# Performance work log

Hardware: AMD Instinct MI355X
Metric: run time of the kernel (lower is better)

## Reference

```python
import math
import jax, jax.numpy as jnp
from jax import lax

D_MODEL = 1024
BATCH = 8
SEQ = 8192
DEPTH = 2

GRID_W = 64
CTX_LEN = 256
MIX_WIDTH = D_MODEL
F_WIDTH = D_MODEL // 4
F_GROUPS = 4
F_GROUP_DIM = F_WIDTH // F_GROUPS
ATT_WIDTH = D_MODEL // 2
ATT_HEADS = 4
V_DIM = ATT_WIDTH // ATT_HEADS
QK_DIM = V_DIM // 2
ATT_SCALE = QK_DIM ** -0.5
Q_BLOCK = 128
ROPE_HALF = QK_DIM // 2
ROPE_FREQS = ROPE_HALF // 2
ROPE_BASE = 10000.0
LRU_WIDTH = D_MODEL // 4
LRU_BLOCKS = 4
LRU_BLOCK_DIM = LRU_WIDTH // LRU_BLOCKS
LRU_C = 8.0
CONV_W = 4
CONV_LEFT = (CONV_W - 1) // 2
Q_OFF = F_WIDTH
K_OFF = Q_OFF + ATT_HEADS * 2 * QK_DIM
V_OFF = K_OFF + ATT_HEADS * 2 * QK_DIM
Y_OFF = V_OFF + ATT_WIDTH
R_OFF = Y_OFF + LRU_WIDTH
IN_WIDTH = R_OFF + LRU_WIDTH
N_GROUPS = 4
EXPERTS_PER_GROUP = 8
N_EXPERTS = N_GROUPS * EXPERTS_PER_GROUP
TOP_K = 2
D_EXPERT = D_MODEL // 2
MOE_BLOCK = 256
N_MOD = 6
EPS = 1e-6


def _rms(x, g):
    xf = x.astype(jnp.float32)
    y = xf * lax.rsqrt(jnp.mean(xf * xf, axis=-1, keepdims=True) + EPS)
    return (y * g.astype(jnp.float32)).astype(x.dtype)


def _modulation(cond, w, b):
    m = jax.nn.silu(cond) @ w + b
    return [m[:, None, i * D_MODEL:(i + 1) * D_MODEL] for i in range(N_MOD)]


def _adaln(x, g, shift, scale):
    return _rms(x, g) * (1 + scale) + shift


def _fourier_mix(u):
    B, T, _ = u.shape
    z = u.astype(jnp.float32).reshape(B, T, F_GROUPS, F_GROUP_DIM)
    y = jnp.fft.fft2(z, axes=(1, 3), norm='ortho').real
    return y.reshape(B, T, F_WIDTH).astype(u.dtype)


def _rope_axis(x, ang):
    cos = jnp.cos(ang)[None, :, None, None, :]
    sin = jnp.sin(ang)[None, :, None, None, :]
    x1, x2 = x[..., :ROPE_FREQS], x[..., ROPE_FREQS:]
    return jnp.concatenate([x1 * cos - x2 * sin, x2 * cos + x1 * sin], axis=-1)


def _rope2d(x, ang_row, ang_col):
    y = jnp.concatenate([_rope_axis(x[..., :ROPE_HALF], ang_row),
                         _rope_axis(x[..., ROPE_HALF:], ang_col)], axis=-1)
    return y.astype(x.dtype)


def _diff_attend(q, k, v, lam):
    s = jnp.einsum('bqhmd,bkhmd->bhmqk', q, k).astype(jnp.float32) * ATT_SCALE
    p = jax.nn.softmax(s, axis=-1)
    a = p[:, :, 0] - lam * p[:, :, 1]
    return jnp.einsum('bhqk,bkhd->bqhd', a.astype(v.dtype), v)


def _diff_head_out(o, subln_g, lam_init):
    B, T = o.shape[0], o.shape[1]
    return (_rms(o, subln_g) * (1 - lam_init)).reshape(B, T, ATT_WIDTH)


def _dwconv_centred(x, w, b):
    T = x.shape[1]
    xp = jnp.pad(x, ((0, 0), (CONV_LEFT, CONV_W - 1 - CONV_LEFT), (0, 0)))
    out = b
    for k in range(CONV_W):
        out = out + xp[:, k:k + T] * w[k]
    return out


def _rglru_coeffs(xr, w_a, b_a, w_x, b_x, lam):
    B, T, _ = xr.shape
    xg = xr.reshape(B, T, LRU_BLOCKS, LRU_BLOCK_DIM)
    r = jax.nn.sigmoid(jnp.einsum('btgi,gio->btgo', xg, w_a).reshape(B, T, LRU_WIDTH) + b_a)
    i = jax.nn.sigmoid(jnp.einsum('btgi,gio->btgo', xg, w_x).reshape(B, T, LRU_WIDTH) + b_x)
    log_a = -LRU_C * r.astype(jnp.float32) * jax.nn.softplus(-lam.astype(jnp.float32))
    a = jnp.exp(log_a)
    bt = jnp.sqrt(-jnp.expm1(2.0 * log_a)) * (i * xr).astype(jnp.float32)
    return a, bt


def _scan_combine(left, right):
    a_l, b_l = left
    a_r, b_r = right
    return a_l * a_r, a_r * b_l + b_r


def _linear_scan(a, b, h0, reverse):
    if h0 is not None:
        idx = -1 if reverse else 0
        b = b.at[:, idx].add(a[:, idx] * h0)
    _, h = lax.associative_scan(_scan_combine, (a, b), reverse=reverse, axis=1)
    return h


def _mixer(hx, hc, p, lam_init, need_ctx):
    B, S, _ = hx.shape
    ux = hx @ p['w_in']
    uc = hc @ p['w_in']

    def split_qkv(u):
        T = u.shape[1]
        q = _rms(u[..., Q_OFF:K_OFF].reshape(B, T, ATT_HEADS, 2, QK_DIM), p['q_norm_g'])
        k = _rms(u[..., K_OFF:V_OFF].reshape(B, T, ATT_HEADS, 2, QK_DIM), p['k_norm_g'])
        v = u[..., V_OFF:Y_OFF].reshape(B, T, ATT_HEADS, V_DIM)
        return q, k, v

    qx, kx, vx = split_qkv(ux)
    qc, kc, vc = split_qkv(uc)
    rows_n = S // GRID_W
    row = jnp.repeat(jnp.arange(rows_n, dtype=jnp.float32), GRID_W)
    col = jnp.tile(jnp.arange(GRID_W, dtype=jnp.float32), rows_n)
    freqs = ROPE_BASE ** (-jnp.arange(ROPE_FREQS, dtype=jnp.float32) / ROPE_FREQS)
    ang_r = row[:, None] * freqs
    ang_c = col[:, None] * freqs
    qx = _rope2d(qx, ang_r, ang_c)
    kx = _rope2d(kx, ang_r, ang_c)
    lam = (jnp.exp(jnp.sum(p['lq1'] * p['lk1']).astype(jnp.float32))
           - jnp.exp(jnp.sum(p['lq2'] * p['lk2']).astype(jnp.float32)) + lam_init)
    k_all = jnp.concatenate([kc, kx], axis=1)
    v_all = jnp.concatenate([vc, vx], axis=1)
    nb = S // Q_BLOCK
    qb = qx.reshape(B, nb, Q_BLOCK, ATT_HEADS, 2, QK_DIM).transpose(1, 0, 2, 3, 4, 5)
    ob = lax.map(lambda qq: _diff_attend(qq, k_all, v_all, lam), qb)
    att_x = _diff_head_out(ob.transpose(1, 0, 2, 3, 4).reshape(B, S, ATT_HEADS, V_DIM),
                           p['subln_g'], lam_init)

    def coeffs(xr, d):
        return _rglru_coeffs(xr, p['gate_a_w'][d], p['gate_a_b'][d], p['gate_x_w'][d],
                             p['gate_x_b'][d], p['lru_lambda'][d])

    xr_c = _dwconv_centred(uc[..., R_OFF:], p['conv_w'], p['conv_b'])
    xr_x = _dwconv_centred(ux[..., R_OFF:], p['conv_w'], p['conv_b'])
    a, bt = coeffs(xr_c, 0)
    hc_f = _linear_scan(a, bt, None, False)
    a, bt = coeffs(xr_c, 1)
    hc_b = _linear_scan(a, bt, None, True)
    a, bt = coeffs(xr_x, 0)
    hx_f = _linear_scan(a, bt, hc_f[:, -1], False)
    a, bt = coeffs(xr_x, 1)
    hx_b = _linear_scan(a, bt, hc_b[:, 0], True)
    rec_x = (jax.nn.gelu(ux[..., Y_OFF:R_OFF]).astype(jnp.float32) * (hx_f + hx_b)).astype(hx.dtype)

    y_x = jnp.concatenate([_fourier_mix(ux[..., :F_WIDTH]), att_x, rec_x], axis=-1) @ p['w_out']
    if not need_ctx:
        return y_x, None
    att_c = _diff_head_out(_diff_attend(qc, kc, vc, lam), p['subln_g'], lam_init)
    rec_c = (jax.nn.gelu(uc[..., Y_OFF:R_OFF]).astype(jnp.float32) * (hc_f + hc_b)).astype(hc.dtype)
    y_c = jnp.concatenate([_fourier_mix(uc[..., :F_WIDTH]), att_c, rec_c], axis=-1) @ p['w_out']
    return y_x, y_c


def _hier_moe(xt, w_group, b_group, w_router, b_router, w1, w3, w2):
    N, D = xt.shape
    gp = jax.nn.softmax((xt @ w_group).astype(jnp.float32) + b_group, axis=-1)
    g_idx = jnp.argmax(gp, axis=-1).astype(jnp.int32)
    p_g = jnp.take_along_axis(gp, g_idx[:, None], axis=1)
    el = (xt @ w_router).astype(jnp.float32) + b_router
    cols = g_idx[:, None] * EXPERTS_PER_GROUP + jnp.arange(EXPERTS_PER_GROUP, dtype=jnp.int32)[None]
    el_g = jnp.take_along_axis(el, cols, axis=1)
    top_v, top_i = lax.top_k(el_g, TOP_K)
    wts = jax.nn.softmax(top_v, axis=-1) * p_g
    eid = g_idx[:, None] * EXPERTS_PER_GROUP + top_i.astype(jnp.int32)

    A = N * TOP_K
    eid_f = eid.reshape(A)
    tok_f = jnp.repeat(jnp.arange(N, dtype=jnp.int32), TOP_K)
    w_f = wts.reshape(A)
    order = jnp.argsort(eid_f)
    se, st, sw = eid_f[order], tok_f[order], w_f[order]
    counts = jnp.zeros((N_EXPERTS,), jnp.int32).at[eid_f].add(1)
    starts = jnp.cumsum(counts) - counts
    padded = (counts + MOE_BLOCK - 1) // MOE_BLOCK * MOE_BLOCK
    pends = jnp.cumsum(padded)
    pstarts = pends - padded
    dest = pstarts[se] + jnp.arange(A, dtype=jnp.int32) - starts[se]
    n_blocks = -(-A // MOE_BLOCK) + N_EXPERTS
    P = n_blocks * MOE_BLOCK
    slot_tok = jnp.full((P,), N, jnp.int32).at[dest].set(st)
    slot_w = jnp.zeros((P,), jnp.float32).at[dest].set(sw)
    block_exp = jnp.minimum(jnp.searchsorted(pends, jnp.arange(n_blocks, dtype=jnp.int32) * MOE_BLOCK,
                                             side='right'), N_EXPERTS - 1).astype(jnp.int32)
    xpad = jnp.concatenate([xt, jnp.zeros((1, D), xt.dtype)], axis=0)

    def body(acc, blk):
        e, toks, ws = blk
        xb = xpad[toks]
        hb = jax.nn.silu(xb @ w1[e]) * (xb @ w3[e])
        yb = (hb @ w2[e]) * ws[:, None].astype(xb.dtype)
        return acc.at[toks].add(yb), None

    acc, _ = lax.scan(body, jnp.zeros((N + 1, D), xt.dtype),
                      (block_exp, slot_tok.reshape(n_blocks, MOE_BLOCK), slot_w.reshape(n_blocks, MOE_BLOCK)))
    return acc[:N]


def setup_inputs(seed: int = 0) -> dict:
    key = jax.random.key(seed)
    ks = jax.random.split(key, 32)
    L, D = DEPTH, D_MODEL

    def nrm(k, shape, s):
        return jax.random.normal(k, shape, jnp.float32) * s

    u = jax.random.uniform(ks[22], (L, 2, LRU_WIDTH), jnp.float32, minval=0.9, maxval=0.999)
    s_lru = u ** (1.0 / LRU_C)
    return {
        'x': nrm(ks[0], (BATCH, SEQ, D), 1.0),
        'c': nrm(ks[1], (BATCH, D), 1.0),
        'ctx': nrm(ks[2], (BATCH, CTX_LEN, D), 1.0),
        'c_ctx': nrm(ks[3], (D,), 1.0),
        'w_mod': nrm(ks[4], (L, D, N_MOD * D), 0.5 * D ** -0.5),
        'b_mod': nrm(ks[5], (L, N_MOD * D), 0.01),
        'norm1_g': 1.0 + nrm(ks[6], (L, D), 0.02),
        'norm2_g': 1.0 + nrm(ks[7], (L, D), 0.02),
        'w_in': nrm(ks[8], (L, D, IN_WIDTH), D ** -0.5),
        'q_norm_g': 1.0 + nrm(ks[9], (L, QK_DIM), 0.02),
        'k_norm_g': 1.0 + nrm(ks[10], (L, QK_DIM), 0.02),
        'lambda_q1': nrm(ks[11], (L, QK_DIM), 0.1),
        'lambda_k1': nrm(ks[12], (L, QK_DIM), 0.1),
        'lambda_q2': nrm(ks[13], (L, QK_DIM), 0.1),
        'lambda_k2': nrm(ks[14], (L, QK_DIM), 0.1),
        'subln_g': 1.0 + nrm(ks[15], (L, V_DIM), 0.02),
        'conv_w': nrm(ks[16], (L, CONV_W, LRU_WIDTH), CONV_W ** -0.5),
        'conv_b': nrm(ks[17], (L, LRU_WIDTH), 0.01),
        'gate_a_w': nrm(ks[18], (L, 2, LRU_BLOCKS, LRU_BLOCK_DIM, LRU_BLOCK_DIM), LRU_BLOCK_DIM ** -0.5),
        'gate_a_b': nrm(ks[19], (L, 2, LRU_WIDTH), 0.01),
        'gate_x_w': nrm(ks[20], (L, 2, LRU_BLOCKS, LRU_BLOCK_DIM, LRU_BLOCK_DIM), LRU_BLOCK_DIM ** -0.5),
        'gate_x_b': nrm(ks[21], (L, 2, LRU_WIDTH), 0.01),
        'lru_lambda': jnp.log(s_lru) - jnp.log1p(-s_lru),
        'w_out': nrm(ks[23], (L, MIX_WIDTH, D), MIX_WIDTH ** -0.5),
        'w_group': nrm(ks[24], (L, D, N_GROUPS), D ** -0.5),
        'b_group': nrm(ks[25], (L, N_GROUPS), 0.01),
# ... rest of the reference not shown
```

## Files before the change

kernel.hip:

```cpp
#include <hip/hip_runtime.h>
#include <hip/hip_cooperative_groups.h>
#include <cstdio>
namespace cg = cooperative_groups;

typedef _Float16 half_t;
typedef _Float16 h8 __attribute__((ext_vector_type(8)));
typedef _Float16 h4 __attribute__((ext_vector_type(4)));
typedef __fp16 fp16x2 __attribute__((ext_vector_type(2)));
typedef unsigned u4 __attribute__((ext_vector_type(4)));
typedef float f4 __attribute__((ext_vector_type(4)));
typedef float f16v __attribute__((ext_vector_type(16)));
#define DI __device__ __forceinline__
__device__ __forceinline__ int tid_opaque() { int t = threadIdx.x; asm volatile("" : "+v"(t)); return t; }
#define TIDX tid_opaque()

constexpr int D = 1024, NB_ = 8, SEQ = 8192, CL = 256;
constexpr int TC = NB_ * CL;
constexpr int TX = NB_ * SEQ;
constexpr int TA = TC + TX;
constexpr int KV = CL + SEQ;
constexpr int NIN = 2560;
constexpr int LCAP = 2 * TA;
constexpr float EPS = 1e-6f;

// ... 269 lines not shown
    const float* xm = (row < TC ? P.xcbuf + (size_t)row * D : P.out + (size_t)(row - TC) * D) + fq * 8;
    float ss = 0.f;
#pragma unroll 16
    for (int kk = 0; kk < 32; kk++) {
      const float4 a = *(const float4*)(xm + kk * 32), b = *(const float4*)(xm + kk * 32 + 4);
      ss += a.x * a.x + a.y * a.y + a.z * a.z + a.w * a.w + b.x * b.x + b.y * b.y + b.z * b.z + b.w * b.w;
    }
    ss += shx(ss, 16); ss += shx(ss, 32);
    const float rstd = rsqrtf(ss * (1.f / 1024.f) + EPS);
    const float* sh = P.mod + (size_t)(l * 9 + n) * 6144 + 3 * 1024 + fq * 8; const float* sc = sh + 1024;
    f4 acc[3];
#pragma unroll
    for (int i = 0; i < 3; i++) acc[i] = (f4){0.f, 0.f, 0.f, 0.f};
    half_t* hxo = P.hx + (size_t)row * D + fq * 8;
#pragma unroll 4
    for (int kk = 0; kk < 32; kk++) {
      const int k0 = kk * 32;
      float x[8], g[8], s1[8], s0[8];
      *(float4*)&x[0] = *(const float4*)(xm + k0); *(float4*)&x[4] = *(const float4*)(xm + k0 + 4);
      *(float4*)&g[0] = *(const float4*)(gam + fq * 8 + k0); *(float4*)&g[4] = *(const float4*)(gam + fq * 8 + k0 + 4);
      *(float4*)&s1[0] = *(const float4*)(sc + k0); *(float4*)&s1[4] = *(const float4*)(sc + k0 + 4);
      *(float4*)&s0[0] = *(const float4*)(sh + k0); *(float4*)&s0[4] = *(const float4*)(sh + k0 + 4);
      h8 hi, lo;
#pragma unroll
      for (int i = 0; i < 8; i++) {
        float v = x[i] * rstd * g[i] * (1.f + s1[i]) + s0[i];
        hi[i] = (half_t)v; lo[i] = (half_t)(v - (float)hi[i]);
      }
      *(h8*)(hxo + k0) = hi;
#pragma unroll
      for (int n3 = 0; n3 < 3; n3++) {
        h8 bh = *(const h8*)(Whi + (size_t)(n3 * 16 + fr) * 1024 + k0 + fq * 8);
        h8 bl = *(const h8*)(Wlo + (size_t)(n3 * 16 + fr) * 1024 + k0 + fq * 8);
        acc[n3] = mfma16(hi, bh, acc[n3]); acc[n3] = mfma16(lo, bh, acc[n3]); acc[n3] = mfma16(hi, bl, acc[n3]);
      }
    }
    __builtin_amdgcn_wave_barrier();
#pragma unroll
    for (int n3 = 0; n3 < 3; n3++)
#pragma unroll
      for (int j = 0; j < 4; j++) lg[(fq * 4 + j) * 48 + n3 * 16 + fr] = acc[n3][j];
    __builtin_amdgcn_wave_barrier();
    if (lane < 16) {
      const int r = r0 + lane;
      const float* L = lg + lane * 48;
      float gl[4]; int gi = 0;
#pragma unroll
      for (int j = 0; j < 4; j++) gl[j] = L[j] + P.b_group[l * 4 + j];
      float gm = gl[0];
#pragma unroll
      for (int j = 1; j < 4; j++) if (gl[j] > gm) { gm = gl[j]; gi = j; }
      float gs = 0.f;
#pragma unroll
      for (int j = 0; j < 4; j++) gs += expf(gl[j] - gm);
      const float pg = 1.f / gs;
      float el[8];
#pragma unroll
      for (int j = 0; j < 8; j++) el[j] = L[4 + gi * 8 + j] + P.b_router[l * 32 + gi * 8 + j];
      int i0 = 0; float v0 = el[0];
#pragma unroll
      for (int j = 1; j < 8; j++) if (el[j] > v0) { v0 = el[j]; i0 = j; }
      int i1 = -1; float v1 = -3.0e38f;
#pragma unroll
      for (int j = 0; j < 8; j++) if (j != i0 && el[j] > v1) { v1 = el[j]; i1 = j; }
      const float ex = expf(v1 - v0);
      const float w0 = pg / (1.f + ex), w1 = pg * ex / (1.f + ex);
      const int e0 = gi * 8 + i0, e1 = gi * 8 + i1;
      int p0 = atomicAdd(&P.cnt[l * 32 + e0], 1); P.list[(size_t)e0 * LCAP + p0] = 2 * r;
      int p1 = atomicAdd(&P.cnt[l * 32 + e1], 1); P.list[(size_t)e1 * LCAP + p1] = 2 * r + 1;
      P.tokW[2 * r] = w0; P.tokW[2 * r + 1] = w1;
    }
    __builtin_amdgcn_wave_barrier();
  }
}

DI h8 lds128(unsigned a) { h8 r; asm volatile("ds_read_b128 %0, %1" : "=v"(r) : "v"(a)); return r; }
DI void tie(h8& x) { asm volatile("" : "+v"(x)); }
DI unsigned lds_addr(const void* p) { return (unsigned)(size_t)p; }
#define WAIT_LGKM(n) asm volatile("s_waitcnt lgkmcnt(" #n ")" ::: "memory")
DI void raw_barrier() { asm volatile("" ::: "memory"); __builtin_amdgcn_s_barrier(); asm volatile("" ::: "memory"); }
DI void slot_rc(int i, int& row, int& coff) { int s = i * 256 + TIDX; row = s >> 3; coff = ((s & 7) ^ ((row >> 1) & 7)) * 8; }

template <class AF, class BF>
DI void gemm256(AF aptr, BF bptr, int nk, char* smem, f4 (&acc)[8][4]) {
  const int tid = TIDX, lane = tid & 63, wave = tid >> 6, fr = lane & 15, fq = lane >> 4, wr = wave >> 1, wc = wave & 1;
#pragma unroll
  for (int m = 0; m < 8; m++)
#pragma unroll
    for (int n = 0; n < 4; n++) acc[m][n] = (f4){0.f, 0.f, 0.f, 0.f};
  auto issue = [&](int kt, int st) {
    char* d = smem + st * 49152 + tid * 16;
#pragma unroll
    for (int i = 0; i < 8; i++) glds16(aptr(i) + kt * 64, d + i * 4096);
#pragma unroll
    for (int i = 0; i < 4; i++) glds16(bptr(i) + kt * 64, d + 32768 + i * 4096);
  };
  const unsigned sw = (unsigned)((fq ^ (fr >> 1)) << 4);
  const unsigned offA = (wr * 128 + fr) * 128 + sw, offB = 32768 + (wc * 64 + fr) * 128 + sw;
  const unsigned sbase = lds_addr(smem);
  issue(0, 0);
  if (nk > 1) issue(1, 1);
  int st = 0;
#pragma unroll 1
  for (int kt = 0; kt < nk; kt++) {
    if (kt + 1 < nk) asm volatile("s_waitcnt vmcnt(12)" ::: "memory"); else wait_vm0();
    raw_barrier();
    if (kt + 2 < nk) issue(kt + 2, st == 0 ? 2 : st - 1);
    const unsigned base = sbase + st * 49152;
    st = st == 2 ? 0 : st + 1;
    h8 a0[8], b0[4], a1[8], b1[4];
#pragma unroll
    for (int m = 0; m < 8; m++) a0[m] = lds128(base + offA + m * 2048);
#pragma unroll
    for (int n = 0; n < 4; n++) b0[n] = lds128(base + offB + n * 2048);
#pragma unroll
    for (int m = 0; m < 8; m++) a1[m] = lds128(base + (offA ^ 64) + m * 2048);
#pragma unroll
    for (int n = 0; n < 4; n++) b1[n] = lds128(base + (offB ^ 64) + n * 2048);
    WAIT_LGKM(12);
#pragma unroll
    for (int m = 0; m < 8; m++) tie(a0[m]);
#pragma unroll
    for (int n = 0; n < 4; n++) tie(b0[n]);
#pragma unroll
    for (int m = 0; m < 8; m++)
#pragma unroll
      for (int n = 0; n < 4; n++) acc[m][n] = mfma16(a0[m], b0[n], acc[m][n]);
    WAIT_LGKM(0);
#pragma unroll
    for (int m = 0; m < 8; m++) tie(a1[m]);
#pragma unroll
    for (int n = 0; n < 4; n++) tie(b1[n]);
#pragma unroll
    for (int m = 0; m < 8; m++)
#pragma unroll
      for (int n = 0; n < 4; n++) acc[m][n] = mfma16(a1[m], b1[n], acc[m][n]);
  }
  raw_barrier();
}
DI bool xcd_tile(int it, int MT, int NT, int& mt, int& nt) {
  const int x = blockIdx.x & 7, j = blockIdx.x >> 3;
  const int nsn = NT >> 2, nsm = (MT + 7) >> 3;
  const int s = x + 8 * it;
  if (s >= nsm * nsn) return false;
  const int sm = s / nsn, sn = s % nsn;
  mt = sm * 8 + (j >> 2); nt = sn * 4 + (j & 3);
  return true;
}
DI int slot_col() { int t = TIDX; return ((t & 7) ^ ((t >> 4) & 7)) * 8; }

DI float dpp_row_sum(float v) {
  v += __builtin_bit_cast(float, __builtin_amdgcn_update_dpp(0, __builtin_bit_cast(int, v), 0x128, 0xf, 0xf, false));
  v += __builtin_bit_cast(float, __builtin_amdgcn_update_dpp(0, __builtin_bit_cast(int, v), 0x124, 0xf, 0xf, false));
  v += __builtin_bit_cast(float, __builtin_amdgcn_update_dpp(0, __builtin_bit_cast(int, v), 0x122, 0xf, 0xf, false));
  v += __builtin_bit_cast(float, __builtin_amdgcn_update_dpp(0, __builtin_bit_cast(int, v), 0x121, 0xf, 0xf, false));
  return v;
}
DI void stage_put(char* stg, int ml, int n, int j, int fr, int fq, float v) { *(half_t*)(stg + (ml * 16 + fq * 4 + j) * 144 + (n * 16 + fr) * 2) = (half_t)v; }
template <class RP, class SC>
DI void stage_flush(char* stg, int h, RP rowptr, SC rowscale) {
  const int lane = TIDX & 63;
  __builtin_amdgcn_wave_barrier();
#pragma unroll
  for (int i = 0; i < 8; i++) {
    const int c = i * 64 + lane, row = c >> 3, c16 = c & 7;
    h8 v = *(const h8*)(stg + row * 144 + c16 * 16);
    half_t* d = rowptr(h * 64 + row);
    if (d) { rowscale(h * 64 + row, v); *(h8*)(d + c16 * 8) = v; }
  }
  __builtin_amdgcn_wave_barrier();
}
template <class VF, class RP, class SC>
DI void wave_store_tile(VF val, char* stg, RP rowptr, SC rowscale) {
  const int lane = TIDX & 63, fr = lane & 15, fq = lane >> 4;
#pragma unroll
  for (int h = 0; h < 2; h++) {
#pragma unroll
    for (int ml = 0; ml < 4; ml++)
#pragma unroll
      for (int n = 0; n < 4; n++)
#pragma unroll
        for (int j = 0; j < 4; j++) stage_put(stg, ml, n, j, fr, fq, val(h * 4 + ml, n, j));
    stage_flush(stg, h, rowptr, rowscale);
  }
}
DI void gemm_in_phase(const Params& P, int l, char* smem) {
  const int tid = TIDX;
  const half_t* Wt = P.WtIn + (size_t)l * NIN * 1024;
  const int sc = slot_col(), srow = tid >> 3;
#pragma unroll 1
  for (int it = 0;; it++) {
    int mt, nt;
    if (!xcd_tile(it, 264, 20, mt, nt)) break;
    if (mt >= 264) continue;
    asm volatile("" : "+s"(mt), "+s"(nt));
    f4 acc[8][4];
    {
      const half_t* a0 = P.hx + (size_t)(mt * 256 + srow) * D + sc; const half_t* b0 = Wt + (size_t)(nt * 128 + srow) * D + sc;
      gemm256([&](int i) { return a0 + (size_t)i * 32 * D; }, [&](int i) { return b0 + (size_t)i * 32 * D; }, 16, smem, acc);
    }
    const int tid2 = TIDX, lane = tid2 & 63, wave = tid2 >> 6, fr = lane & 15, fq = lane >> 4, wr = wave >> 1, wc = wave & 1;
    const int r0 = mt * 256 + wr * 128;
    const bool isctx = r0 < TC;
    int b, pos0;
    if (isctx) { b = r0 >> 8; pos0 = r0 & 255; } else { b = (r0 - TC) >> 13; pos0 = 256 + ((r0 - TC) & 8191); }
    char* stg = smem + 98304 + wave * 12288;
    auto noscale = [](int, h8&) {};
    if (nt < 4 || nt >= 16) {
      half_t* dst; int ld, c0; bool gel = false;
      if (nt < 4) { dst = P.QF; ld = 512; c0 = nt * 128; }
      else if (nt < 18) { dst = P.gy; ld = 256; c0 = (nt - 16) * 128; gel = true; }
      else { dst = P.rr; ld = 256; c0 = (nt - 18) * 128; }
      half_t* base = dst + (size_t)r0 * ld + c0 + wc * 64;
      if (gel) wave_store_tile([&](int m, int n, int j) { return gelu_tanh(acc[m][n][j]); }, stg, [&](int r) { return base + (size_t)r * ld; }, noscale);
      else wave_store_tile([&](int m, int n, int j) { return acc[m][n][j]; }, stg, [&](int r) { return base + (size_t)r * ld; }, noscale);
    } else if (nt < 12) {
      const bool isq = nt < 8; const int head = isq ? nt - 4 : nt - 8;
      const float* gvec = (isq ? P.q_norm_g : P.k_norm_g) + l * 64;
      const float qs = isq ? 0.125f * 1.4426950408889634f : 1.f;
      float gg[4];
#pragma unroll
      for (int n = 0; n < 4; n++) gg[n] = gvec[n * 16 + fr] * qs;
      float2 rr2[2];
      const int tp0 = pos0 - 256;
      if (!isctx) { rr2[0] = P.rope[(tp0 >> 6) * 16 + fr]; rr2[1] = P.rope[((tp0 >> 6) + 1) * 16 + fr]; }
      half_t* base = (isq ? P.q + (size_t)r0 * 512 : P.kall + ((size_t)b * KV + pos0) * 512) + head * 128 + wc * 64;
#pragma unroll
      for (int mh = 0; mh < 2; mh++) {
#pragma unroll
        for (int mm = 0; mm < 4; mm++) {
          const int m = mh * 4 + mm;
#pragma unroll
          for (int j = 0; j < 4; j++) {
            float ss = 0.f;
#pragma unroll
            for (int n = 0; n < 4; n++) ss += acc[m][n][j] * acc[m][n][j];
            ss = dpp_row_sum(ss);
            const float rstd = rsqrtf(ss * (1.f / 64.f) + EPS);
            float o[4];
#pragma unroll
            for (int n = 0; n < 4; n++) o[n] = acc[m][n][j] * rstd * gg[n];
            if (!isctx) {
              const float2 cr = rr2[mh], cc = P.rope[(mm * 16 + fq * 4 + j) * 16 + fr];
              float a0 = o[0] * cr.x - o[1] * cr.y, a1 = o[1] * cr.x + o[0] * cr.y;
              float a2 = o[2] * cc.x - o[3] * cc.y, a3 = o[3] * cc.x + o[2] * cc.y;
              o[0] = a0; o[1] = a1; o[2] = a2; o[3] = a3;
            }
#pragma unroll
            for (int n = 0; n < 4; n++) stage_put(stg, mm, n, j, fr, fq, o[n]);
          }
        }
        stage_flush(stg, mh, [&](int r) { return base + (size_t)r * 512; }, noscale);
      }
    } else {
      const int head = nt - 12;
#pragma unroll
      for (int m = 0; m < 8; m++)
#pragma unroll
        for (int n = 0; n < 4; n++) {
          h4 o; o[0] = (half_t)acc[m][n][0]; o[1] = (half_t)acc[m][n][1]; o[2] = (half_t)acc[m][n][2]; o[3] = (half_t)acc[m][n][3];
          int d = wc * 64 + n * 16 + fr;
          asm volatile("" : "+v"(d) :: "memory");
          *(h4*)(P.vT + ((size_t)(b * 4 + head) * 128 + d) * KV + pos0 + m * 16 + fq * 4) = o;
        }
    }
  }
}

DI void gemm_out_phase(const Params& P, int l, char* smem) {
  const int tid = TIDX, lane = tid & 63, wave = tid >> 6, fr = lane & 15, fq = lane >> 4, wr = wave >> 1, wc = wave & 1;
  const half_t* Wt = P.WtOut + (size_t)l * 1048576;
  const int mt0 = l == 0 ? 0 : TC / 256;
  const int sc = slot_col(), srow = tid >> 3;
#pragma unroll 1
  for (int it = 0;; it++) {
    int mt, nt;
    if (!xcd_tile(it, 264 - mt0, 8, mt, nt)) break;
    mt += mt0;
    if (mt >= 264) continue;
    asm volatile("" : "+s"(mt), "+s"(nt));
    f4 acc[8][4];
    {
      const half_t* a0 = P.mix + (size_t)(mt * 256 + srow) * D + sc; const half_t* b0 = Wt + (size_t)(nt * 128 + srow) * D + sc;
      gemm256([&](int i) { return a0 + (size_t)i * 32 * D; }, [&](int i) { return b0 + (size_t)i * 32 * D; }, 16, smem, acc);
    }
    const int r0 = mt * 256 + wr * 128;
    const int n = row_mod(r0);
    const float* g1 = P.mod + (size_t)(l * 9 + n) * 6144 + 2 * 1024;
    const float* res; float* dst;
    if (r0 < TC) { res = P.ctx + (size_t)r0 * D; dst = P.xcbuf + (size_t)r0 * D; }
    else { dst = P.out + (size_t)(r0 - TC) * D; res = l == 0 ? P.x + (size_t)(r0 - TC) * D : dst; }
#pragma unroll
    for (int m = 0; m < 8; m++) {
      int rb = m * 16 + fq * 4;
      asm volatile("" : "+v"(rb) :: "memory");
#pragma unroll
      for (int nn = 0; nn < 4; nn++) {
        const int c = nt * 128 + wc * 64 + nn * 16 + fr; const float g = g1[c];
#pragma unroll
        for (int j = 0; j < 4; j++) { size_t o = (size_t)(rb + j) * D + c; dst[o] = res[o] + g * acc[m][nn][j]; }
      }
    }
  }
}

DI void moe_prefix(const Params& P, int l, int* tb) {
  __syncthreads();
  if (TIDX == 0) { int s = 0; for (int e = 0; e < 32; e++) { tb[e] = s; s += (P.cnt[l * 32 + e] + 255) >> 8; } tb[32] = s; }
  __syncthreads();
}
DI void moe_e1_phase(const Params& P, int l, char* smem, int* tb) {
  const int tid = TIDX, lane = tid & 63, wave = tid >> 6, fr = lane & 15, fq = lane >> 4, wr = wave >> 1, wc = wave & 1;
  moe_prefix(P, l, tb);
  const int sc = slot_col(), srow = tid >> 3;
#pragma unroll 1
  for (int it = 0;; it++) {
    int rt, nt;
    if (!xcd_tile(it, tb[32], 8, rt, nt)) break;
    if (rt >= tb[32]) continue;
    asm volatile("" : "+s"(rt), "+s"(nt));
    int e = 0;
    while (tb[e + 1] <= rt) e++;
    const int rl = rt - tb[e], cnt = P.cnt[l * 32 + e];
    const int* lst = P.list + (size_t)e * LCAP;
    const half_t* w1 = P.Wt1 + ((size_t)(l * 32 + e) * 512 + nt * 64) * 1024 + sc;
    const half_t* w3 = P.Wt3 + ((size_t)(l * 32 + e) * 512 + nt * 64) * 1024 + sc;
    int tok[8];
#pragma unroll
    for (int i = 0; i < 8; i++) tok[i] = lst[min(rl * 256 + i * 32 + srow, cnt - 1)] >> 1;
    f4 acc[8][4];
    gemm256([&](int i) { return P.hx + (size_t)tok[i] * D + sc; },
            [&](int i) { return ((i & 1) ? w3 : w1) + (size_t)((i >> 1) * 32 + srow) * 1024; },
            16, smem, acc);
    {
      const int tid2 = TIDX, lane2 = tid2 & 63, wave2 = tid2 >> 6, fr2 = lane2 & 15, fq2 = lane2 >> 4, wr2 = wave2 >> 1, wc2 = wave2 & 1;
      char* stg = smem + 98304 + wave2 * 12288;
      half_t* Hd = P.H + ((size_t)rt * 256 + wr2 * 128) * 512 + nt * 64 + wc2 * 32;
#pragma unroll
      for (int h = 0; h < 2; h++) {
#pragma unroll
        for (int ml = 0; ml < 4; ml++)
#pragma unroll
          for (int n = 0; n < 2; n++)
#pragma unroll
            for (int j = 0; j < 4; j++) {
              float a1 = acc[h * 4 + ml][n][j], a3 = acc[h * 4 + ml][n + 2][j];
              *(half_t*)(stg + (ml * 16 + fq2 * 4 + j) * 80 + (n * 16 + fr2) * 2) = (half_t)(a1 * sigmoidf_(a1) * a3);
            }
        __builtin_amdgcn_wave_barrier();
#pragma unroll
        for (int i = 0; i < 4; i++) {
          const int c = i * 64 + lane2, row = c >> 2, c16 = c & 3;
          h8 v = *(const h8*)(stg + row * 80 + c16 * 16);
          *(h8*)(Hd + (size_t)(h * 64 + row) * 512 + c16 * 8) = v;
        }
        __builtin_amdgcn_wave_barrier();
      }
    }
  }
}
DI void moe_e2_phase(const Params& P, int l, char* smem, int* tb) {
  const int tid = TIDX, lane = tid & 63, wave = tid >> 6, fr = lane & 15, fq = lane >> 4, wr = wave >> 1, wc = wave & 1;
  moe_prefix(P, l, tb);
  const int sc = slot_col(), srow = tid >> 3;
#pragma unroll 1
  for (int it = 0;; it++) {
    int rt, nt;
    if (!xcd_tile(it, tb[32], 8, rt, nt)) break;
    if (rt >= tb[32]) continue;
    asm volatile("" : "+s"(rt), "+s"(nt));
    int e = 0;
    while (tb[e + 1] <= rt) e++;
    const int rl = rt - tb[e], cnt = P.cnt[l * 32 + e];
    const int* lst = P.list + (size_t)e * LCAP;
    f4 acc[8][4];
    {
      const half_t* a0 = P.H + ((size_t)rt * 256 + srow) * 512 + sc;
      const half_t* b0 = P.Wt2 + ((size_t)(l * 32 + e) * 1024 + nt * 128 + srow) * 512 + sc;
      gemm256([&](int i) { return a0 + (size_t)i * 32 * 512; }, [&](int i) { return b0 + (size_t)i * 32 * 512; }, 8, smem, acc);
    }
    {
      const int tid2 = TIDX, wave2 = tid2 >> 6, wr2 = wave2 >> 1, wc2 = wave2 & 1;
      char* stg = smem + 98304 + wave2 * 12288;
      float wrow = 0.f;
      wave_store_tile([&](int m, int n, int j) { return acc[m][n][j]; }, stg,
        [&](int r) -> half_t* {
          const int idx = rl * 256 + wr2 * 128 + r;
          if (idx >= cnt) return nullptr;
          const int a = lst[idx]; wrow = P.tokW[a];
          return P.yA + (size_t)a * D + nt * 128 + wc2 * 64;
        },
        [&](int, h8& v) {
#pragma unroll
          for (int u = 0; u < 8; u++) v[u] = (half_t)(wrow * (float)v[u]);
        });
    }
  }
}

DI int swap23(int x) { return (x & ~12) | ((x & 4) << 1) | ((x & 8) >> 1); }
DI void attn_item(const Params& P, int l, int b, int head, int row0, int nkeys, char* smem) {
  const int tid = TIDX, lane = tid & 63, wave = tid >> 6, ql = lane & 31, hh = lane >> 5;
  const float lam = P.consts[l * 4 + 0], negc = -P.consts[l * 4 + 1], lam_init = P.consts[l * 4 + 2];
  const int myrow = row0 + wave * 32 + ql;
  h8 qf[2][4];
  {
    const half_t* qp = P.q + (size_t)myrow * 512 + head * 128 + hh * 8;
#pragma unroll
    for (int m = 0; m < 2; m++)
#pragma unroll
      for (int s = 0; s < 4; s++) { qf[m][s] = *(const h8*)(qp + m * 64 + s * 16); }
#pragma unroll
    for (int m = 0; m < 2; m++)
#pragma unroll
      for (int s = 0; s < 4; s++) tie(qf[m][s]);
  }
  f16v o0[4], o1[4];
#pragma unroll
  for (int dt = 0; dt < 4; dt++)
#pragma unroll
    for (int i = 0; i < 16; i++) { o0[dt][i] = 0.f; o1[dt][i] = 0.f; }
  float ls0 = 0.f, ls1 = 0.f;
  const half_t* kp[4]; const half_t* vp[4];
  {
    const half_t* kbase = P.kall + (size_t)b * KV * 512 + head * 128;
    const half_t* vbase = P.vT + (size_t)(b * 4 + head) * 128 * KV;
#pragma unroll
    for (int i = 0; i < 4; i++) {
      int s = i * 256 + tid;
      int row = s >> 4, c = (s & 15) ^ (row & 15); kp[i] = kbase + (size_t)row * 512 + c * 8;
      int vr = s >> 3, vc = (s & 7) ^ ((vr >> 1) & 7); vp[i] = vbase + (size_t)vr * KV + vc * 8;
    }
  }
  const int ntile = nkeys >> 6;
  const unsigned sbase = lds_addr(smem);
  auto issue = [&](int t) {
    char* d = smem + (t % 3) * 32768 + tid * 16;
#pragma unroll
    for (int i = 0; i < 4; i++) { glds16(kp[i] + (size_t)t * 64 * 512, d + i * 4096); glds16(vp[i] + t * 64, d + 16384 + i * 4096); }
  };
  unsigned koff[2];
  const int kr_lo = swap23(ql), ksw = kr_lo & 15;
  koff[0] = kr_lo * 256; koff[1] = (32 + kr_lo) * 256;
  unsigned voff[4];
#pragma unroll
  for (int dt = 0; dt < 4; dt++) { int vrow = dt * 32 + ql; voff[dt] = 16384 + vrow * 128; }
  const int vsw = (ql >> 1) & 7;
  f16v negcv;
#pragma unroll
  for (int i = 0; i < 16; i++) negcv[i] = negc;
  h8 pp0[2], pp1[2];
  unsigned pendV = 0; int pendkt = 0; bool pend = false;
  auto half_step = [&](h8 (&kf)[8], unsigned cur, int kt) {
    h8 vf[8];
    if (pend) {
#pragma unroll
      for (int sp = 0; sp < 2; sp++)
#pragma unroll
        for (int dt = 0; dt < 4; dt++) vf[sp * 4 + dt] = lds128(pendV + voff[dt] + (((pendkt * 4 + sp * 2 + hh) ^ vsw) << 4));
    }
    f16v s0 = mfma32(kf[0], qf[0][0], negcv), s1 = mfma32(kf[4], qf[1][0], negcv);
#pragma unroll
    for (int st = 1; st < 4; st++) { s0 = mfma32(kf[st], qf[0][st], s0); s1 = mfma32(kf[4 + st], qf[1][st], s1); }
    if (pend) {
      WAIT_LGKM(0);
#pragma unroll
      for (int i = 0; i < 8; i++) tie(vf[i]);
#pragma unroll
      for (int sp = 0; sp < 2; sp++)
#pragma unroll
        for (int dt = 0; dt < 4; dt++) { o0[dt] = mfma32(vf[sp * 4 + dt], pp0[sp], o0[dt]); o1[dt] = mfma32(vf[sp * 4 + dt], pp1[sp], o1[dt]); }
    }
#pragma unroll
    for (int i = 0; i < 16; i++) { s0[i] = __builtin_amdgcn_exp2f(s0[i]); ls0 += s0[i]; s1[i] = __builtin_amdgcn_exp2f(s1[i]); ls1 += s1[i]; }
#pragma unroll
    for (int sp = 0; sp < 2; sp++) {
      u4 a, c;
      a[0] = pk2(s0[8*sp+0], s0[8*sp+1]); a[1] = pk2(s0[8*sp+2], s0[8*sp+3]); a[2] = pk2(s0[8*sp+4], s0[8*sp+5]); a[3] = pk2(s0[8*sp+6], s0[8*sp+7]);
      c[0] = pk2(s1[8*sp+0], s1[8*sp+1]); c[1] = pk2(s1[8*sp+2], s1[8*sp+3]); c[2] = pk2(s1[8*sp+4], s1[8*sp+5]); c[3] = pk2(s1[8*sp+6], s1[8*sp+7]);
// ... 276 lines not shown
  for (int ms = 0; ms < 4; ms++)
#pragma unroll
    for (int j = 0; j < 4; j++) {
      const int f2 = wr * 64 + ms * 16 + fq * 4 + j;
      half_t* d0 = P.mix + (size_t)(TC + b * SEQ + f1 + 64 * f2) * D + chh * 128 + wc * 64 + fr;
#pragma unroll
      for (int ns = 0; ns < 4; ns++) d0[ns * 16] = (half_t)acc[ms][ns][j];
    }
}
DI void fftC_item(const Params& P, int it, char* smem) {
  const int b = it >> 1, chh = it & 1;
  const int lane = TIDX & 63, wave = TIDX >> 6, fr = lane & 15, fq = lane >> 4, wr = wave >> 1, wc = wave & 1;
#pragma unroll 1
  for (int mh = 0; mh < 2; mh++) {
    f4 acc[4][4]; zero44(acc);
#pragma unroll 1
    for (int part = 0; part < 2; part++) {
      __syncthreads();
      fft_load(P.QF + (size_t)(b * CL) * 512 + part * 256 + chh * 128, 512, 256, smem, 512, 0);
      __syncthreads();
      fft_mma(P.DC + part * 256, 512, 8, smem, 512, acc, [&](int ms) { return mh * 128 + wr * 64 + ms * 16 + fr; });
    }
#pragma unroll
    for (int ms = 0; ms < 4; ms++)
#pragma unroll
      for (int j = 0; j < 4; j++) {
        const int f = mh * 128 + wr * 64 + ms * 16 + fq * 4 + j;
        half_t* d0 = P.mix + (size_t)(b * CL + f) * D + chh * 128 + wc * 64 + fr;
#pragma unroll
        for (int ns = 0; ns < 4; ns++) d0[ns * 16] = (half_t)acc[ms][ns][j];
      }
  }
}

#ifndef MX
#define MX 15
#endif
DI void mix_phase(const Params& P, int l, char* smem, int* s_item, int qi) {
  const int nL = 0, nA = 0, nC = l == 0 ? 64 : 0, nFA = 2048, nFC = l == 0 ? 16 : 0;
  const int total = nL + nA + nC + nFA + nFC;
  {
    const int g = blockIdx.x & 3;
    lru_load_w(P, l, g, smem);
    for (int u = blockIdx.x >> 2; u < NB_ * 132; u += gridDim.x >> 2) lru_tile(P, l, u / 132, u % 132, g, smem, false);
  }
  int stage = 0;
  for (;;) {
    __syncthreads();
    if (TIDX == 0) *s_item = stage == 0 ? atomicAdd(&P.qctr[8 + qi * 8 + (blockIdx.x & 7)], 1) : atomicAdd(&P.qctr[qi], 1);
    __syncthreads();
    int it = *s_item;
    int kind = -1, b = 0, head = 0, row0 = 0, nk = 0;
    if (stage == 0) {
      if (it >= 256) { stage = 1; continue; }
      const int pair = (blockIdx.x & 7) + 8 * (it >> 6);
      b = pair >> 2; head = pair & 3; row0 = TC + b * SEQ + (it & 63) * 128; nk = KV; kind = 0;
    } else {
      if (it >= total) break;
      if (it < nC) { b = it >> 3; head = (it >> 1) & 3; row0 = b * CL + (it & 1) * 128; nk = CL; kind = 0; }
      else if (it < nC + nFA) { kind = 1; it -= nC; }
      else { kind = 2; it -= nC + nFA; }
    }
    if (kind == 0) attn_item(P, l, b, head, row0, nk, smem);
    else if (kind == 1) fftA_item(P, it, smem);
    else fftC_item(P, it, smem);
  }
}

DI void grid_barrier(unsigned* ctr, unsigned target) {
  asm volatile("s_waitcnt vmcnt(0)" ::: "memory");
  __syncthreads();
  if (threadIdx.x == 0) {
    __builtin_amdgcn_fence(__ATOMIC_RELEASE, "agent");
    asm volatile("s_waitcnt vmcnt(0)" ::: "memory");
    __hip_atomic_fetch_add(ctr, 1u, __ATOMIC_RELAXED, __HIP_MEMORY_SCOPE_AGENT);
    while (__hip_atomic_load(ctr, __ATOMIC_RELAXED, __HIP_MEMORY_SCOPE_AGENT) < target) __builtin_amdgcn_s_sleep(1);
    __builtin_amdgcn_fence(__ATOMIC_ACQUIRE, "agent");
    asm volatile("s_waitcnt vmcnt(0)" ::: "memory");
  }
  __syncthreads();
}
__global__ void __launch_bounds__(256, 1) fwd_megakernel(Params Pin) {
  Params P = Pin; bind_ws(P);
  __shared__ __attribute__((aligned(16))) char smem[147456];
  __shared__ int tb[33];
  __shared__ int s_item;
  cg::grid_group grid = cg::this_grid();
  unsigned* bar = (unsigned*)(P.ws + O_bar); unsigned bk = 0;
#ifndef PH
#define PH 0xFFFF
#endif
#if PH & 1
  phase0(P, smem);
#endif
  grid.sync();
  for (int l = 0; l < 2; l++) {
#if PH & 2
    row1_phase(P, l == 0 ? -1 : 0, l, 0);
#endif
    grid_barrier(bar, (++bk) * gridDim.x);
#if PH & 4
    gemm_in_phase(P, l, smem);
#ifdef DUP_GEMM
    grid_barrier(bar, (++bk) * gridDim.x);
    gemm_in_phase(P, l, smem);
#endif
#endif
    grid_barrier(bar, (++bk) * gridDim.x);
#if PH & 8
    mix_phase(P, l, smem, &s_item, l);
#ifdef DUP_MIX
    grid_barrier(bar, (++bk) * gridDim.x);
    mix_phase(P, l, smem, &s_item, 2 + l);
#endif
#endif
    grid_barrier(bar, (++bk) * gridDim.x);
#if PH & 16
    if (blockIdx.x >= gridDim.x - 16) lru_carry_item(P, gridDim.x - 1 - blockIdx.x);
    for (int it = blockIdx.x; it < 1024; it += gridDim.x) fftB_item(P, it, smem);
#endif
    grid_barrier(bar, (++bk) * gridDim.x);
#if PH & 512
    {
      const int g = blockIdx.x & 3;
      __syncthreads();
      lru_load_w(P, l, g, smem);
      for (int u = blockIdx.x >> 2; u < NB_ * 132; u += gridDim.x >> 2) lru_tile(P, l, u / 132, u % 132, g, smem, true);
    }
#endif
    grid_barrier(bar, (++bk) * gridDim.x);
#if PH & 32
    gemm_out_phase(P, l, smem);
#endif
    grid_barrier(bar, (++bk) * gridDim.x);
#if PH & 64
    row2_phase(P, l, l == 0 ? 0 : TC, smem);
#endif
    grid_barrier(bar, (++bk) * gridDim.x);
#if PH & 128
    moe_e1_phase(P, l, smem, tb);
#ifdef DUP_GEMM
    grid_barrier(bar, (++bk) * gridDim.x);
    moe_e1_phase(P, l, smem, tb);
#endif
#endif
    grid_barrier(bar, (++bk) * gridDim.x);
#if PH & 256
    moe_e2_phase(P, l, smem, tb);
#ifdef DUP_GEMM
    grid_barrier(bar, (++bk) * gridDim.x);
    moe_e2_phase(P, l, smem, tb);
#endif
#endif
    grid_barrier(bar, (++bk) * gridDim.x);
  }
#if PH & 2
  row1_phase(P, 1, -1, TC);
#endif
}

extern "C" void kernel_launch(void* const* d_in, const int* in_sizes, int n_in, void* d_out, int out_size, void* d_ws, size_t ws_size,
                              hipStream_t stream) {
  static int grid_blocks = 0;
  if (!grid_blocks) {
    int dev = 0, cus = 0, per_cu = 0;
    hipGetDevice(&dev);
    hipDeviceGetAttribute(&cus, hipDeviceAttributeMultiprocessorCount, dev);
// ... 16 lines not shown
```

Baseline: 11.97 ms.

## Prefetch next GEMM tile's first stages during epilogue in persistent GEMM phases

The input-projection, MoE expert-1 and expert-2 GEMM loops now compute the next tile's coordinates and issue its first two global-to-LDS K stages before running the current tile's epilogue. This lets the loads overlap the store and normalisation work. The rope table is cached in extra LDS, per-tile norm and rope constants are hoisted ahead of the epilogue, and the expert-2 scatter now preloads token indices and weights. The cost is more live registers and larger LDS, and it relies on the epilogue staging area not overlapping the first two pipeline buffers.

Result: no change. 11.80 ms (-1.4%).

```diff
diff --git a/kernel.hip b/kernel.hip
--- a/kernel.hip
+++ b/kernel.hip
@@ -375,6 +375,20 @@
 DI void slot_rc(int i, int& row, int& coff) { int s = i * 256 + TIDX; row = s >> 3; coff = ((s & 7) ^ ((row >> 1) & 7)) * 8; }
 
 template <class AF, class BF>
+DI void gemm_prologue(AF aptr, BF bptr, int nk, char* smem) {
+  const int tid = TIDX;
+#pragma unroll
+  for (int st = 0; st < 2; st++) {
+    if (st < nk) {
+      char* d = smem + st * 49152 + tid * 16;
+#pragma unroll
+      for (int i = 0; i < 8; i++) glds16(aptr(i) + st * 64, d + i * 4096);
+#pragma unroll
+      for (int i = 0; i < 4; i++) glds16(bptr(i) + st * 64, d + 32768 + i * 4096);
+    }
+  }
+}
+template <bool PRE = false, class AF, class BF>
 DI void gemm256(AF aptr, BF bptr, int nk, char* smem, f4 (&acc)[8][4]) {
   const int tid = TIDX, lane = tid & 63, wave = tid >> 6, fr = lane & 15, fq = lane >> 4, wr = wave >> 1, wc = wave & 1;
 #pragma unroll
@@ -391,8 +405,7 @@
   const unsigned sw = (unsigned)((fq ^ (fr >> 1)) << 4);
   const unsigned offA = (wr * 128 + fr) * 128 + sw, offB = 32768 + (wc * 64 + fr) * 128 + sw;
   const unsigned sbase = lds_addr(smem);
-  issue(0, 0);
-  if (nk > 1) issue(1, 1);
+  if (!PRE) { issue(0, 0); if (nk > 1) issue(1, 1); }
   int st = 0;
 #pragma unroll 1
   for (int kt = 0; kt < nk; kt++) {
@@ -440,6 +453,12 @@
   mt = sm * 8 + (j >> 2); nt = sn * 4 + (j & 3);
   return true;
 }
+DI bool next_tile(int& it, int MT, int NT, int& mt, int& nt) {
+  for (;; it++) {
+    if (!xcd_tile(it, MT, NT, mt, nt)) return false;
+    if (mt < MT) return true;
+  }
+}
 DI int slot_col() { int t = TIDX; return ((t & 7) ^ ((t >> 4) & 7)) * 8; }
 
 DI float dpp_row_sum(float v) {
@@ -481,22 +500,48 @@
   const int tid = TIDX;
   const half_t* Wt = P.WtIn + (size_t)l * NIN * 1024;
   const int sc = slot_col(), srow = tid >> 3;
+  {
+    float2* rcl = (float2*)(smem + 147456);
+    for (int i = tid; i < 1024; i += 256) rcl[i] = P.rope[i];
+    __syncthreads();
+  }
+  int it = 0, mt, nt;
+  bool have = next_tile(it, 264, 20, mt, nt);
+  const half_t* a0 = nullptr; const half_t* b0 = nullptr;
+  if (have) {
+    asm volatile("" : "+s"(mt), "+s"(nt));
+    a0 = P.hx + (size_t)(mt * 256 + srow) * D + sc; b0 = Wt + (size_t)(nt * 128 + srow) * D + sc;
+    gemm_prologue([&](int i) { return a0 + (size_t)i * 32 * D; }, [&](int i) { return b0 + (size_t)i * 32 * D; }, 16, smem);
+  }
 #pragma unroll 1
-  for (int it = 0;; it++) {
-    int mt, nt;
-    if (!xcd_tile(it, 264, 20, mt, nt)) break;
-    if (mt >= 264) continue;
-    asm volatile("" : "+s"(mt), "+s"(nt));
+  while (have) {
     f4 acc[8][4];
-    {
-      const half_t* a0 = P.hx + (size_t)(mt * 256 + srow) * D + sc; const half_t* b0 = Wt + (size_t)(nt * 128 + srow) * D + sc;
-      gemm256([&](int i) { return a0 + (size_t)i * 32 * D; }, [&](int i) { return b0 + (size_t)i * 32 * D; }, 16, smem, acc);
-    }
+    gemm256<true>([&](int i) { return a0 + (size_t)i * 32 * D; }, [&](int i) { return b0 + (size_t)i * 32 * D; }, 16, smem, acc);
     const int tid2 = TIDX, lane = tid2 & 63, wave = tid2 >> 6, fr = lane & 15, fq = lane >> 4, wr = wave >> 1, wc = wave & 1;
     const int r0 = mt * 256 + wr * 128;
     const bool isctx = r0 < TC;
     int b, pos0;
     if (isctx) { b = r0 >> 8; pos0 = r0 & 255; } else { b = (r0 - TC) >> 13; pos0 = 256 + ((r0 - TC) & 8191); }
+    const bool isqk = nt >= 4 && nt < 12;
+    float gg[4] = {0.f, 0.f, 0.f, 0.f}; float2 rr2[2] = {make_float2(1.f, 0.f), make_float2(1.f, 0.f)};
+    if (isqk) {
+      const float* gvec = (nt < 8 ? P.q_norm_g : P.k_norm_g) + l * 64;
+      const float qs = nt < 8 ? 0.125f * 1.4426950408889634f : 1.f;
+#pragma unroll
+      for (int n = 0; n < 4; n++) gg[n] = gvec[n * 16 + fr] * qs;
+      if (!isctx) { const int tp0 = pos0 - 256; rr2[0] = P.rope[(tp0 >> 6) * 16 + fr]; rr2[1] = P.rope[((tp0 >> 6) + 1) * 16 + fr]; }
+    }
+#pragma unroll
+    for (int n = 0; n < 4; n++) asm volatile("" : "+v"(gg[n]));
+    asm volatile("" : "+v"(rr2[0].x), "+v"(rr2[0].y), "+v"(rr2[1].x), "+v"(rr2[1].y));
+    int it2 = it + 1, mt2, nt2;
+    const bool have2 = next_tile(it2, 264, 20, mt2, nt2);
+    const half_t* a1 = a0; const half_t* b1 = b0;
+    if (have2) {
+      asm volatile("" : "+s"(mt2), "+s"(nt2));
+      a1 = P.hx + (size_t)(mt2 * 256 + srow) * D + sc; b1 = Wt + (size_t)(nt2 * 128 + srow) * D + sc;
+      gemm_prologue([&](int i) { return a1 + (size_t)i * 32 * D; }, [&](int i) { return b1 + (size_t)i * 32 * D; }, 16, smem);
+    }
     char* stg = smem + 98304 + wave * 12288;
     auto noscale = [](int, h8&) {};
     if (nt < 4 || nt >= 16) {
@@ -509,14 +554,7 @@
       else wave_store_tile([&](int m, int n, int j) { return acc[m][n][j]; }, stg, [&](int r) { return base + (size_t)r * ld; }, noscale);
     } else if (nt < 12) {
       const bool isq = nt < 8; const int head = isq ? nt - 4 : nt - 8;
-      const float* gvec = (isq ? P.q_norm_g : P.k_norm_g) + l * 64;
-      const float qs = isq ? 0.125f * 1.4426950408889634f : 1.f;
-      float gg[4];
-#pragma unroll
-      for (int n = 0; n < 4; n++) gg[n] = gvec[n * 16 + fr] * qs;
-      float2 rr2[2];
-      const int tp0 = pos0 - 256;
-      if (!isctx) { rr2[0] = P.rope[(tp0 >> 6) * 16 + fr]; rr2[1] = P.rope[((tp0 >> 6) + 1) * 16 + fr]; }
+      const float2* rcl = (const float2*)(smem + 147456);
       half_t* base = (isq ? P.q + (size_t)r0 * 512 : P.kall + ((size_t)b * KV + pos0) * 512) + head * 128 + wc * 64;
 #pragma unroll
       for (int mh = 0; mh < 2; mh++) {
@@ -534,7 +572,7 @@
 #pragma unroll
             for (int n = 0; n < 4; n++) o[n] = acc[m][n][j] * rstd * gg[n];
             if (!isctx) {
-              const float2 cr = rr2[mh], cc = P.rope[(mm * 16 + fq * 4 + j) * 16 + fr];
+              const float2 cr = rr2[mh], cc = rcl[(mm * 16 + fq * 4 + j) * 16 + fr];
               float a0 = o[0] * cr.x - o[1] * cr.y, a1 = o[1] * cr.x + o[0] * cr.y;
               float a2 = o[2] * cc.x - o[3] * cc.y, a3 = o[3] * cc.x + o[2] * cc.y;
               o[0] = a0; o[1] = a1; o[2] = a2; o[3] = a3;
@@ -557,6 +595,7 @@
           *(h4*)(P.vT + ((size_t)(b * 4 + head) * 128 + d) * KV + pos0 + m * 16 + fq * 4) = o;
         }
     }
+    mt = mt2; nt = nt2; it = it2; have = have2; a0 = a1; b0 = b1;
   }
 }
 
@@ -603,28 +642,43 @@
   __syncthreads();
 }
 DI void moe_e1_phase(const Params& P, int l, char* smem, int* tb) {
-  const int tid = TIDX, lane = tid & 63, wave = tid >> 6, fr = lane & 15, fq = lane >> 4, wr = wave >> 1, wc = wave & 1;
+  const int tid = TIDX;
   moe_prefix(P, l, tb);
   const int sc = slot_col(), srow = tid >> 3;
-#pragma unroll 1
-  for (int it = 0;; it++) {
-    int rt, nt;
-    if (!xcd_tile(it, tb[32], 8, rt, nt)) break;
-    if (rt >= tb[32]) continue;
-    asm volatile("" : "+s"(rt), "+s"(nt));
+  const int MT = tb[32];
+  auto setup = [&](int rt, int nt, int (&tok)[8], const half_t*& w1, const half_t*& w3) {
     int e = 0;
     while (tb[e + 1] <= rt) e++;
     const int rl = rt - tb[e], cnt = P.cnt[l * 32 + e];
     const int* lst = P.list + (size_t)e * LCAP;
-    const half_t* w1 = P.Wt1 + ((size_t)(l * 32 + e) * 512 + nt * 64) * 1024 + sc;
-    const half_t* w3 = P.Wt3 + ((size_t)(l * 32 + e) * 512 + nt * 64) * 1024 + sc;
-    int tok[8];
+    w1 = P.Wt1 + ((size_t)(l * 32 + e) * 512 + nt * 64) * 1024 + sc;
+    w3 = P.Wt3 + ((size_t)(l * 32 + e) * 512 + nt * 64) * 1024 + sc;
 #pragma unroll
     for (int i = 0; i < 8; i++) tok[i] = lst[min(rl * 256 + i * 32 + srow, cnt - 1)] >> 1;
+  };
+  int it = 0, rt, nt;
+  bool have = next_tile(it, MT, 8, rt, nt);
+  int tok[8]; const half_t* w1 = nullptr; const half_t* w3 = nullptr;
+  if (have) {
+    asm volatile("" : "+s"(rt), "+s"(nt));
+    setup(rt, nt, tok, w1, w3);
+    gemm_prologue([&](int i) { return P.hx + (size_t)tok[i] * D + sc; }, [&](int i) { return ((i & 1) ? w3 : w1) + (size_t)((i >> 1) * 32 + srow) * 1024; }, 16, smem);
+  }
+#pragma unroll 1
+  while (have) {
     f4 acc[8][4];
-    gemm256([&](int i) { return P.hx + (size_t)tok[i] * D + sc; },
-            [&](int i) { return ((i & 1) ? w3 : w1) + (size_t)((i >> 1) * 32 + srow) * 1024; },
-            16, smem, acc);
+    gemm256<true>([&](int i) { return P.hx + (size_t)tok[i] * D + sc; },
+                  [&](int i) { return ((i & 1) ? w3 : w1) + (size_t)((i >> 1) * 32 + srow) * 1024; }, 16, smem, acc);
+    int it2 = it + 1, rt2, nt2;
+    const bool have2 = next_tile(it2, MT, 8, rt2, nt2);
+    int tok2[8]; const half_t* w1n = w1; const half_t* w3n = w3;
+#pragma unroll
+    for (int i = 0; i < 8; i++) tok2[i] = tok[i];
+    if (have2) {
+      asm volatile("" : "+s"(rt2), "+s"(nt2));
+      setup(rt2, nt2, tok2, w1n, w3n);
+      gemm_prologue([&](int i) { return P.hx + (size_t)tok2[i] * D + sc; }, [&](int i) { return ((i & 1) ? w3n : w1n) + (size_t)((i >> 1) * 32 + srow) * 1024; }, 16, smem);
+    }
     {
       const int tid2 = TIDX, lane2 = tid2 & 63, wave2 = tid2 >> 6, fr2 = lane2 & 15, fq2 = lane2 >> 4, wr2 = wave2 >> 1, wc2 = wave2 & 1;
       char* stg = smem + 98304 + wave2 * 12288;
@@ -650,44 +704,90 @@
         __builtin_amdgcn_wave_barrier();
       }
     }
+    rt = rt2; nt = nt2; it = it2; have = have2; w1 = w1n; w3 = w3n;
+#pragma unroll
+    for (int i = 0; i < 8; i++) tok[i] = tok2[i];
   }
 }
 DI void moe_e2_phase(const Params& P, int l, char* smem, int* tb) {
-  const int tid = TIDX, lane = tid & 63, wave = tid >> 6, fr = lane & 15, fq = lane >> 4, wr = wave >> 1, wc = wave & 1;
+  const int tid = TIDX;
   moe_prefix(P, l, tb);
   const int sc = slot_col(), srow = tid >> 3;
+  const int MT = tb[32];
+  auto ptrs = [&](int rt, int nt, const half_t*& a0, const half_t*& b0) {
+    int e = 0;
+    while (tb[e + 1] <= rt) e++;
+    a0 = P.H + ((size_t)rt * 256 + srow) * 512 + sc;
+    b0 = P.Wt2 + ((size_t)(l * 32 + e) * 1024 + nt * 128 + srow) * 512 + sc;
+  };
+  int it = 0, rt, nt;
+  bool have = next_tile(it, MT, 8, rt, nt);
+  const half_t* a0 = nullptr; const half_t* b0 = nullptr;
+  if (have) {
+    asm volatile("" : "+s"(rt), "+s"(nt));
+    ptrs(rt, nt, a0, b0);
+    gemm_prologue([&](int i) { return a0 + (size_t)i * 32 * 512; }, [&](int i) { return b0 + (size_t)i * 32 * 512; }, 8, smem);
+  }
 #pragma unroll 1
-  for (int it = 0;; it++) {
-    int rt, nt;
-    if (!xcd_tile(it, tb[32], 8, rt, nt)) break;
-    if (rt >= tb[32]) continue;
-    asm volatile("" : "+s"(rt), "+s"(nt));
+  while (have) {
+    f4 acc[8][4];
+    gemm256<true>([&](int i) { return a0 + (size_t)i * 32 * 512; }, [&](int i) { return b0 + (size_t)i * 32 * 512; }, 8, smem, acc);
+    const int tid2 = TIDX, lane2 = tid2 & 63, wave2 = tid2 >> 6, wr2 = wave2 >> 1, wc2 = wave2 & 1;
     int e = 0;
     while (tb[e + 1] <= rt) e++;
     const int rl = rt - tb[e], cnt = P.cnt[l * 32 + e];
     const int* lst = P.list + (size_t)e * LCAP;
-    f4 acc[8][4];
+    int aa[2][8]; float ww[2][8];
+#pragma unroll
+    for (int h = 0; h < 2; h++)
+#pragma unroll
+      for (int i = 0; i < 8; i++) {
+        const int idx = rl * 256 + wr2 * 128 + h * 64 + ((i * 64 + lane2) >> 3);
+        aa[h][i] = idx < cnt ? lst[idx] : -1;
+      }
+#pragma unroll
+    for (int h = 0; h < 2; h++)
+#pragma unroll
+      for (int i = 0; i < 8; i++) ww[h][i] = aa[h][i] >= 0 ? P.tokW[aa[h][i]] : 0.f;
+#pragma unroll
+    for (int h = 0; h < 2; h++)
+#pragma unroll
+      for (int i = 0; i < 8; i++) asm volatile("" : "+v"(ww[h][i]), "+v"(aa[h][i]));
+    int it2 = it + 1, rt2, nt2;
+    const bool have2 = next_tile(it2, MT, 8, rt2, nt2);
+    const half_t* a1 = a0; const half_t* b1 = b0;
+    if (have2) {
+      asm volatile("" : "+s"(rt2), "+s"(nt2));
+      ptrs(rt2, nt2, a1, b1);
+      gemm_prologue([&](int i) { return a1 + (size_t)i * 32 * 512; }, [&](int i) { return b1 + (size_t)i * 32 * 512; }, 8, smem);
+    }
     {
-      const half_t* a0 = P.H + ((size_t)rt * 256 + srow) * 512 + sc;
-      const half_t* b0 = P.Wt2 + ((size_t)(l * 32 + e) * 1024 + nt * 128 + srow) * 512 + sc;
-      gemm256([&](int i) { return a0 + (size_t)i * 32 * 512; }, [&](int i) { return b0 + (size_t)i * 32 * 512; }, 8, smem, acc);
-    }
-    {
-      const int tid2 = TIDX, wave2 = tid2 >> 6, wr2 = wave2 >> 1, wc2 = wave2 & 1;
       char* stg = smem + 98304 + wave2 * 12288;
-      float wrow = 0.f;
-      wave_store_tile([&](int m, int n, int j) { return acc[m][n][j]; }, stg,
-        [&](int r) -> half_t* {
-          const int idx = rl * 256 + wr2 * 128 + r;
-          if (idx >= cnt) return nullptr;
-          const int a = lst[idx]; wrow = P.tokW[a];
-          return P.yA + (size_t)a * D + nt * 128 + wc2 * 64;
-        },
-        [&](int, h8& v) {
-#pragma unroll
-          for (int u = 0; u < 8; u++) v[u] = (half_t)(wrow * (float)v[u]);
-        });
-    }
+      const int fr2 = lane2 & 15, fq2 = lane2 >> 4;
+#pragma unroll
+      for (int h = 0; h < 2; h++) {
+#pragma unroll
+        for (int ml = 0; ml < 4; ml++)
+#pragma unroll
+          for (int n = 0; n < 4; n++)
+#pragma unroll
+            for (int j = 0; j < 4; j++) stage_put(stg, ml, n, j, fr2, fq2, acc[h * 4 + ml][n][j]);
+        __builtin_amdgcn_wave_barrier();
+#pragma unroll
+        for (int i = 0; i < 8; i++) {
+          const int c = i * 64 + lane2, row = c >> 3, c16 = c & 7;
+          h8 v = *(const h8*)(stg + row * 144 + c16 * 16);
+          if (aa[h][i] >= 0) {
+            const float w = ww[h][i];
+#pragma unroll
+            for (int u = 0; u < 8; u++) v[u] = (half_t)(w * (float)v[u]);
+            *(h8*)(P.yA + (size_t)aa[h][i] * D + nt * 128 + wc2 * 64 + c16 * 8) = v;
+          }
+        }
+        __builtin_amdgcn_wave_barrier();
+      }
+    }
+    rt = rt2; nt = nt2; it = it2; have = have2; a0 = a1; b0 = b1;
   }
 }
 
@@ -1130,7 +1230,7 @@
 }
 __global__ void __launch_bounds__(256, 1) fwd_megakernel(Params Pin) {
   Params P = Pin; bind_ws(P);
-  __shared__ __attribute__((aligned(16))) char smem[147456];
+  __shared__ __attribute__((aligned(16))) char smem[147456 + 8192];
   __shared__ int tb[33];
   __shared__ int s_item;
   cg::grid_group grid = cg::this_grid();
```
